# Kernel optimization log

Hardware: AMD Instinct MI355X
Metric: run time of the kernel (lower is better)

## Reference

```python
import jax, jax.numpy as jnp
from jax import lax
import numpy as np

D_MODEL = 1024
BATCH = 8
SEQ = 4096
DEPTH = 1
DEC_BATCH = 32
DEC_SEQ = 1
PAST_LEN = 16384

MIX_WIDTH = D_MODEL
DN_HEADS = 4
DN_DK = 128
DN_DV = 128
DN_QK = DN_HEADS * DN_DK
DN_V = DN_HEADS * DN_DV
CONV_CH = 2 * DN_QK + DN_V
CONV_W = 4
DN_CHUNK = 64
AT_HEADS = 8
AT_HEAD_DIM = 64
AT_WIDTH = AT_HEADS * AT_HEAD_DIM
BRANCHES = ((128, 1), (512, 4), (2048, 16))
WINDOW = 2048
D_FF = 4 * D_MODEL
IN_SIZES = (CONV_CH, DN_V, DN_HEADS, DN_HEADS, 3 * AT_WIDTH)
IN_DIM = CONV_CH + DN_V + 2 * DN_HEADS + 3 * AT_WIDTH
EPS = 1e-6


def rmsnorm(x, w):
    xf = x.astype(jnp.float32)
    y = xf * lax.rsqrt(jnp.mean(xf * xf, axis=-1, keepdims=True) + EPS) * w.astype(jnp.float32)
    return y.astype(x.dtype)


def l2norm(x):
    return x * lax.rsqrt(jnp.sum(x * x, axis=-1, keepdims=True) + EPS)


def alibi_slopes(n):
    return 2.0 ** (-8.0 * jnp.arange(1, n + 1, dtype=jnp.float32) / n)


def _to_chunks(a, nc):
    N, Tp, H = a.shape[:3]
    a = a.reshape((N, nc, DN_CHUNK, H) + a.shape[3:])
    return jnp.moveaxis(a, (1, 3), (0, 2))


def gated_delta(q, k, v, beta, g, state0):
    N, T, H, Dk = q.shape
    Dv = v.shape[-1]
    nc = -(-T // DN_CHUNK)
    Tp = nc * DN_CHUNK
    p4 = ((0, 0), (0, Tp - T), (0, 0), (0, 0))
    p3 = ((0, 0), (0, Tp - T), (0, 0))
    q = _to_chunks(jnp.pad(q, p4), nc)
    k = _to_chunks(jnp.pad(k, p4), nc)
    v = _to_chunks(jnp.pad(v, p4), nc)
    beta = _to_chunks(jnp.pad(beta, p3), nc)
    g = _to_chunks(jnp.pad(g, p3), nc)
    gc = jnp.cumsum(g, axis=-1)
    ci = jnp.arange(DN_CHUNK)
    incl = ci[:, None] >= ci[None, :]
    strict = ci[:, None] > ci[None, :]
    decay = jnp.exp(jnp.where(incl, gc[..., :, None] - gc[..., None, :], -jnp.inf))
    kb = k * beta[..., None]
    m = jnp.where(strict, jnp.einsum('...ik,...jk->...ij', kb, k) * decay, 0.0)
    a = m + jnp.eye(DN_CHUNK, dtype=m.dtype)
    rhs = jnp.concatenate([v * beta[..., None], kb * jnp.exp(gc)[..., None]], axis=-1)
    sol = lax.linalg.triangular_solve(a, rhs, left_side=True, lower=True, unit_diagonal=True)
    u, w = sol[..., :Dv], sol[..., Dv:]
    qk = jnp.where(incl, jnp.einsum('...ik,...jk->...ij', q, k) * decay, 0.0)

    def step(S, inp):
        qc, kc, uc, wc, qkc, gcc = inp
        v_new = uc - jnp.einsum('nhck,nhkv->nhcv', wc, S)
        o = (jnp.einsum('nhck,nhkv->nhcv', qc * jnp.exp(gcc)[..., None], S)
             + jnp.einsum('nhij,nhjv->nhiv', qkc, v_new))
        gl = gcc[..., -1]
        S = (S * jnp.exp(gl)[..., None, None]
             + jnp.einsum('nhck,nhcv->nhkv', kc * jnp.exp(gl[..., None] - gcc)[..., None], v_new))
        return S, o

    state, o = lax.scan(step, state0, (q, k, u, w, qk, gc))
    o = jnp.moveaxis(o, (0, 2), (1, 3)).reshape(N, Tp, H, Dv)[:, :T]
    return o, state


def banded_attention(q, k, v, slopes, dil, band):
    N, L, H, Dh = q.shape
    nb = L // band
    qb = q.reshape(N, nb, band, H, Dh)
    pad = ((0, 0), (band, 0), (0, 0), (0, 0))
    kp = jnp.pad(k, pad).reshape(N, nb + 1, band, H, Dh)
    vp = jnp.pad(v, pad).reshape(N, nb + 1, band, H, Dh)
    kw = jnp.concatenate([kp[:, :-1], kp[:, 1:]], axis=2)
    vw = jnp.concatenate([vp[:, :-1], vp[:, 1:]], axis=2)
    s = jnp.einsum('nbqhd,nbkhd->nbhqk', qb, kw).astype(jnp.float32) * (AT_HEAD_DIM ** -0.5)
    qi = jnp.arange(band)[:, None] + band
    kj = jnp.arange(2 * band)[None, :]
    dist = qi - kj
    blk = jnp.arange(nb)[:, None, None]
    mask = (dist >= 0)[None] & (dist <= band)[None] & (blk * band + kj[None] - band >= 0)
    bias = -slopes[:, None, None] * (dil * dist).astype(jnp.float32)[None]
    s = jnp.where(mask[None, :, None], s + bias[None, None], -jnp.inf)
    lse = jax.nn.logsumexp(s, axis=-1)
    p = jnp.exp(s - lse[..., None])
    o = jnp.einsum('nbhqk,nbkhd->nbqhd', p, vw.astype(jnp.float32))
    return o.reshape(N, L, H, Dh), jnp.swapaxes(lse, 2, 3).reshape(N, L, H)


def combine_branches(outs, lses):
    wts = jax.nn.softmax(jnp.stack(lses, axis=0), axis=0)
    return jnp.einsum('gnth,gnthd->nthd', wts, jnp.stack(outs, axis=0))


def dilated_attn_prompt(q, k, v, slopes):
    N, T, H, Dh = q.shape
    outs, lses = [], []
    for win, dil in BRANCHES:
        band = win // dil
        span = dil * band
        Tp = -(-T // span) * span
        Q = Tp // dil

        def to_res(a):
            a = jnp.pad(a, ((0, 0), (0, Tp - T), (0, 0), (0, 0)))
            return a.reshape(N, Q, dil, H, Dh).transpose(0, 2, 1, 3, 4).reshape(N * dil, Q, H, Dh)

        o, lse = banded_attention(to_res(q), to_res(k), to_res(v), slopes, dil, band)
        o = o.reshape(N, dil, Q, H, Dh).transpose(0, 2, 1, 3, 4).reshape(N, Tp, H, Dh)[:, :T]
        lse = lse.reshape(N, dil, Q, H).transpose(0, 2, 1, 3).reshape(N, Tp, H)[:, :T]
        outs.append(o)
        lses.append(lse)
    return combine_branches(outs, lses)


def dilated_attn_sample(q, kc, vc, L, slopes):
    T = q.shape[1]
    outs, lses = [], []
    for win, dil in BRANCHES:
        band = win // dil
        r = jnp.arange(band + 1)
        idx = L + jnp.arange(T)[:, None] - r[None, :] * dil
        valid = idx >= 0
        idxc = jnp.maximum(idx, 0)
        kg = kc[:, idxc]
        vg = vc[:, idxc]
        s = jnp.einsum('nthd,ntrhd->nthr', q, kg).astype(jnp.float32) * (AT_HEAD_DIM ** -0.5)
        s = s - slopes[:, None] * (r * dil).astype(jnp.float32)[None, :]
        s = jnp.where(valid[None, :, None, :], s, -jnp.inf)
        lse = jax.nn.logsumexp(s, axis=-1)
        p = jnp.exp(s - lse[..., None])
        outs.append(jnp.einsum('nthr,ntrhd->nthd', p, vg.astype(jnp.float32)))
        lses.append(lse)
    return combine_branches(outs, lses)


def mixer(h, conv_prev, ssm_prev, kbuf, vbuf, w_in, conv_w, a_log, dt_bias, dn_norm, w_out, prompt):
    N, T, _ = h.shape
    proj = h @ w_in
    offs = [int(o) for o in np.cumsum(IN_SIZES)[:-1]]
    dn_qkv, dn_z, dn_b, dn_a, at_qkv = jnp.split(proj, offs, axis=-1)

    xc = jnp.concatenate([conv_prev.astype(dn_qkv.dtype), dn_qkv], axis=1)
    y = xc[:, 0:T] * conv_w[0]
    for i in range(1, CONV_W):
        y = y + xc[:, i:i + T] * conv_w[i]
    y = jax.nn.silu(y).astype(jnp.float32)
    conv_new = xc[:, T:]
    qd, kd, vd = jnp.split(y, [DN_QK, 2 * DN_QK], axis=-1)
    qd = l2norm(qd.reshape(N, T, DN_HEADS, DN_DK)) * (DN_DK ** -0.5)
    kd = l2norm(kd.reshape(N, T, DN_HEADS, DN_DK))
    vd = vd.reshape(N, T, DN_HEADS, DN_DV)
    beta = jax.nn.sigmoid(dn_b.astype(jnp.float32))
    g = -jnp.exp(a_log.astype(jnp.float32)) * jax.nn.softplus(dn_a.astype(jnp.float32) + dt_bias.astype(jnp.float32))
    od, ssm_new = gated_delta(qd, kd, vd, beta, g, ssm_prev.astype(jnp.float32))
    od = od * lax.rsqrt(jnp.mean(od * od, axis=-1, keepdims=True) + EPS) * dn_norm.astype(jnp.float32)
    od = od * jax.nn.silu(dn_z.astype(jnp.float32).reshape(N, T, DN_HEADS, DN_DV))
    od = od.reshape(N, T, DN_V).astype(h.dtype)

    qa, ka, va = [a.reshape(N, T, AT_HEADS, AT_HEAD_DIM) for a in jnp.split(at_qkv, 3, axis=-1)]
    slopes = alibi_slopes(AT_HEADS)
    if prompt:
        oa = dilated_attn_prompt(qa, ka, va, slopes)
        keep = min(WINDOW, T)
        k_new, v_new = ka[:, T - keep:], va[:, T - keep:]
    else:
        L = kbuf.shape[1]
        kc = jnp.concatenate([kbuf.astype(ka.dtype), ka], axis=1)
        vc = jnp.concatenate([vbuf.astype(va.dtype), va], axis=1)
        oa = dilated_attn_sample(qa, kc, vc, L, slopes)
        keep = min(WINDOW, L + T)
        k_new, v_new = kc[:, L + T - keep:], vc[:, L + T - keep:]
    oa = oa.reshape(N, T, AT_WIDTH).astype(h.dtype)

    out = jnp.concatenate([od, oa], axis=-1) @ w_out
    return out, conv_new, ssm_new.astype(h.dtype), k_new, v_new


def forward_group(x, conv_st, ssm_st, k_st, v_st, ln_mix, w_in, dn_conv_w, dn_a_log, dn_dt_bias,
                  dn_norm, w_out, ln_ffn, w_ffn_up, w_ffn_down, ln_final, prompt):
    N = x.shape[0]
    convs, ssms, ks, vs = [], [], [], []
    for l in range(DEPTH):
        if prompt:
            conv_prev = jnp.zeros((N, CONV_W - 1, CONV_CH), x.dtype)
            ssm_prev = jnp.zeros((N, DN_HEADS, DN_DK, DN_DV), jnp.float32)
            kb = None
            vb = None
        else:
            conv_prev, ssm_prev, kb, vb = conv_st[l], ssm_st[l], k_st[l], v_st[l]
        h = rmsnorm(x, ln_mix[l])
        mix, c_new, s_new, k_new, v_new = mixer(h, conv_prev, ssm_prev, kb, vb, w_in[l], dn_conv_w[l],
                                                dn_a_log[l], dn_dt_bias[l], dn_norm[l], w_out[l], prompt)
        x = x + mix
        h = rmsnorm(x, ln_ffn[l])
        x = x + jnp.square(jax.nn.relu(h @ w_ffn_up[l])) @ w_ffn_down[l]
        convs.append(c_new)
        ssms.append(s_new)
        ks.append(k_new)
        vs.append(v_new)
    y = rmsnorm(x, ln_final)
    return y, jnp.stack(convs), jnp.stack(ssms), jnp.stack(ks), jnp.stack(vs)


def setup_inputs(seed: int = 0) -> dict:
    key = jax.random.key(seed)
    ks = jax.random.split(key, 18)
    f32 = jnp.float32
    nrm = jax.random.normal
    buf = min(WINDOW, PAST_LEN)
    dt = jnp.exp(jax.random.uniform(ks[10], (DEPTH, DN_HEADS), f32, minval=np.log(1e-3), maxval=np.log(1e-1)))
    return {
        'x_prompt': nrm(ks[0], (BATCH, SEQ, D_MODEL), f32),
        'x_sample': nrm(ks[1], (DEC_BATCH, DEC_SEQ, D_MODEL), f32),
        'state_conv': nrm(ks[2], (DEPTH, DEC_BATCH, CONV_W - 1, CONV_CH), f32),
        'state_ssm': 0.05 * nrm(ks[3], (DEPTH, DEC_BATCH, DN_HEADS, DN_DK, DN_DV), f32),
        'cache_win_k': nrm(ks[4], (DEPTH, DEC_BATCH, buf, AT_HEADS, AT_HEAD_DIM), f32),
        'cache_win_v': nrm(ks[5], (DEPTH, DEC_BATCH, buf, AT_HEADS, AT_HEAD_DIM), f32),
        'ln_mix': 1.0 + 0.02 * nrm(ks[6], (DEPTH, D_MODEL), f32),
        'w_in': nrm(ks[7], (DEPTH, D_MODEL, IN_DIM), f32) * D_MODEL ** -0.5,
        'dn_conv_w': nrm(ks[8], (DEPTH, CONV_W, CONV_CH), f32) * CONV_W ** -0.5,
        'dn_a_log': jnp.log(jax.random.uniform(ks[9], (DEPTH, DN_HEADS), f32, minval=1.0, maxval=16.0)),
        'dn_dt_bias': dt + jnp.log(-jnp.expm1(-dt)),
        'dn_norm': 1.0 + 0.02 * nrm(ks[11], (DEPTH, DN_DV), f32),
        'w_out': nrm(ks[12], (DEPTH, MIX_WIDTH, D_MODEL), f32) * MIX_WIDTH ** -0.5,
        'ln_ffn': 1.0 + 0.02 * nrm(ks[13], (DEPTH, D_MODEL), f32),
        'w_ffn_up': nrm(ks[14], (DEPTH, D_MODEL, D_FF), f32) * D_MODEL ** -0.5,
        'w_ffn_down': nrm(ks[15], (DEPTH, D_FF, D_MODEL), f32) * D_FF ** -0.5,
        'ln_final': 1.0 + 0.02 * nrm(ks[16], (D_MODEL,), f32),
    }

# ... rest of the reference not shown
```

## Files before the change

### kernel.hip

```cpp
#include <hip/hip_runtime.h>
#include <cstdio>
#include <cstdint>
namespace pg8 {
#define PG8_LAS __attribute__((address_space(3)))
typedef unsigned short bf16_t;
typedef short bf16x8 __attribute__((ext_vector_type(8)));
typedef float f32x4 __attribute__((ext_vector_type(4)));
typedef unsigned u32x4 __attribute__((ext_vector_type(4)));
constexpr int BM = 256, BK = 64, HALF = 128, HTB = HALF * BK * 2  , STAGE_BYTES = 8 * HTB, NXCD = 8, WGM = 8;

__host__ __device__ __forceinline__ int lds_byte(int r, int c) { const int st = (r >> 4) * 2 + (c >> 5), rr = r & 15, cc = c & 31, ob = rr * 64 + cc * 2; return st * 1024 + (ob ^ (((ob >> 9) & 1) << 5)); }
__host__ __device__ __forceinline__ void stage_rc(int b, int& R, int& C) { const int st = b / 1024, sb = b % 1024, swz = sb ^ (((sb >> 9) & 1) << 5); R = (st >> 1) * 16 + swz / 64; C = (st & 1) * 32 + (swz % 64) / 2; }
__host__ __device__ __forceinline__ int perm32(int rho) { const int n = rho >> 4, i = rho & 15; return 8 * (i >> 2) + 4 * n + (i & 3); }

struct Unit { int pm, pn; };
struct Gemm { const bf16_t* A; const bf16_t* Bt; int M, N, K; };

struct StaticOrder {
    int nM, nN, nwg, G, c;
    __host__ __device__ void init(int M, int N, int G_, int c_) { nM = M / BM; nN = N / BM; nwg = nM * nN; G = G_; c = c_; }
    __host__ __device__ bool next(int i, Unit& u) const {
        const long L = (long)i * G + c; if (L >= nwg) return false;
        int wgid = (int)L; { const int q = nwg / NXCD, r = nwg % NXCD, xcd = wgid % NXCD, off = wgid / NXCD; wgid = (xcd < r ? xcd * (q + 1) : r * (q + 1) + (xcd - r) * q) + off; }
        const int nig = WGM * nN, gid = wgid / nig, fm = gid * WGM, gsz = (nM - fm) < WGM ? (nM - fm) : WGM;
// ... 484 lines not shown
    lsum += __shfl_xor(lsum, 16); lsum += __shfl_xor(lsum, 32);
    f32x4_t o[4];
#pragma unroll
    for (int dt = 0; dt < 4; ++dt) o[dt] = (f32x4_t){0.f, 0.f, 0.f, 0.f};
    const int q4 = (lane & 15) >> 2, p4 = lane & 3;
#pragma unroll
    for (int pp = 0; pp < 5; ++pp) { const int t0 = 2 * pp, t1 = (pp < 4) ? 2 * pp + 1 : 8;
        u32x4 pb; pb.x = pkbf(sc[t0][0], sc[t0][1]); pb.y = pkbf(sc[t0][2], sc[t0][3]);
        if (pp < 4) { pb.z = pkbf(sc[t1][0], sc[t1][1]); pb.w = pkbf(sc[t1][2], sc[t1][3]); } else { pb.z = 0u; pb.w = 0u; }
        const int r0 = 16 * (w + t0) + 4 * G + q4, r1 = 16 * (w + t1) + 4 * G + q4;
        const int s0 = ((r0 >> 1) & 3) << 1, s1 = ((r1 >> 1) & 3) << 1;
#pragma unroll
        for (int dt = 0; dt < 4; ++dt) { const int c = 2 * dt + (p4 >> 1);
            const s16x4 lo = tr16(Vs + r0 * 128 + 16 * (c ^ s0) + 8 * (p4 & 1)), hi = tr16(Vs + r1 * 128 + 16 * (c ^ s1) + 8 * (p4 & 1));
            const bf16x8 vf = {lo[0], lo[1], lo[2], lo[3], hi[0], hi[1], hi[2], hi[3]};
            o[dt] = __builtin_amdgcn_mfma_f32_16x16x32_bf16(vf, __builtin_bit_cast(bf16x8, pb), o[dt], 0, 0, 0); } }
    const float inv = __builtin_amdgcn_rcpf(lsum);
#pragma unroll
    for (int dt = 0; dt < 4; ++dt) { u32x2 ov; ov.x = pkbf(o[dt][0] * inv, o[dt][1] * inv); ov.y = pkbf(o[dt][2] * inv, o[dt][3] * inv);
        *(u32x2*)(OG + qrow * 512 + a.h * 64 + 16 * dt + 4 * G) = ov; }
    if (G == 0) LSE[qrow * 8 + a.h] = mx + __builtin_amdgcn_logf(lsum);
}
__device__ __forceinline__ void attn_phase(Ctx& C, int n_items, int first, int stride) {
    int it = first; if (it >= n_items) return;
    AttnPre P; AttnItem cur = attn_decode(it);
    attn_prefetch(C, cur, P);
    int par = 0;
    for (;;) {
        LAS unsigned char* buf = C.lds + par * 65536;
        attn_stage(buf, P, C.tid);
        const bf16x8 qf0 = P.q0, qf1 = P.q1;
        __syncthreads();
        const int nit = it + stride; AttnItem nxt = cur;
        if (nit < n_items) { nxt = attn_decode(nit); attn_prefetch(C, nxt, P); }
        attn_compute(C, cur, buf, qf0, qf1);
        if (nit >= n_items) break;
        it = nit; cur = nxt; par ^= 1;
    }
    __syncthreads();
}

__device__ __forceinline__ void smp_delta_item(Ctx& C, int item) {
    const int b = item >> 2, hd = item & 3, tid = C.tid;
    const float* SPROJ = WSP(float, WS_SPROJ) + (size_t)b * NIN; const float* SG = WSP(float, WS_SGATE) + b * 8;
    LAS float* L = (LAS float*)C.lds;
    LAS float* yq = L; LAS float* yk = L + 128; LAS float* yv = L + 256; LAS float* red = L + 384; LAS float* pk = L + 512; LAS float* pq = L + 1024; LAS float* ob = L + 1536;
    if (tid < 384) { const int which = tid >> 7, c = tid & 127; const int ch = which * 512 + hd * 128 + c;
        const float s0 = C.st_conv[((size_t)b * 3 + 0) * CONV_CH + ch], s1 = C.st_conv[((size_t)b * 3 + 1) * CONV_CH + ch], s2 = C.st_conv[((size_t)b * 3 + 2) * CONV_CH + ch], xn = SPROJ[ch];
        const float y = s0 * C.conv_w[ch] + s1 * C.conv_w[CONV_CH + ch] + s2 * C.conv_w[2 * CONV_CH + ch] + xn * C.conv_w[3 * CONV_CH + ch];
        L[tid] = siluf(y);
        float* sc = C.out + O_SCONV + (size_t)b * 3 * CONV_CH; sc[ch] = s1; sc[CONV_CH + ch] = s2; sc[2 * CONV_CH + ch] = xn; }
    __syncthreads();
    if (tid < 192) { const int wv = tid >> 6, lane = tid & 63;
        const float a0 = (wv == 1 ? yk : yq)[lane], a1 = (wv == 1 ? yk : yq)[lane + 64], b0 = (wv == 0 ? yq : yk)[lane], b1 = (wv == 0 ? yq : yk)[lane + 64];
        const float s = wave_sum(a0 * b0 + a1 * b1); if (lane == 0) red[wv] = s; }
    __syncthreads();
    const float rq = rsqrtf(red[0] + EPS) * 0.08838834764831845f, rk = rsqrtf(red[1] + EPS);
    const float qk = red[2] * rq * rk;
    const float beta = SG[hd], gdec = __expf(SG[4 + hd]);
    const int v = tid & 127, kq = tid >> 7;
    const float* S0 = C.st_ssm + ((size_t)(b * 4 + hd) * DK + 32 * kq) * DV + v;
    float sreg[32]; float aks = 0.f, aqs = 0.f;
#pragma unroll
    for (int k = 0; k < 32; ++k) { sreg[k] = S0[(size_t)k * DV]; aks += yk[32 * kq + k] * sreg[k]; aqs += yq[32 * kq + k] * sreg[k]; }
    pk[kq * 128 + v] = aks; pq[kq * 128 + v] = aqs;
    __syncthreads();
    const float kS = ((pk[v] + pk[128 + v]) + (pk[256 + v] + pk[384 + v])) * rk, qS = ((pq[v] + pq[128 + v]) + (pq[256 + v] + pq[384 + v])) * rq;
    const float vnew = beta * (yv[v] - gdec * kS);
    const float o = gdec * qS + qk * vnew;
    float* S1 = C.out + O_SSSM + ((size_t)(b * 4 + hd) * DK + 32 * kq) * DV + v;
#pragma unroll
    for (int k = 0; k < 32; ++k) S1[(size_t)k * DV] = gdec * sreg[k] + (yk[32 * kq + k] * rk) * vnew;
    if (kq == 0) ob[v] = o;
    __syncthreads();
    if (tid < 64) { const float s = wave_sum(ob[tid] * ob[tid] + ob[tid + 64] * ob[tid + 64]); if (tid == 0) red[4] = s; }
    __syncthreads();
    if (tid < 128) { const float rs = rsqrtf(red[4] * (1.f / DV) + EPS); const float z = SPROJ[CONV_CH + hd * 128 + tid];
        const float r = ob[tid] * rs * C.dn_norm[tid] * siluf(z);
        WSP(bf16_t, WS_SMIX)[(size_t)b * D + hd * 128 + tid] = (bf16_t)(pkbf(r, 0.f) & 0xffffu); }
    __syncthreads();
}

__device__ __forceinline__ void smp_attn_task(Ctx& C, int task) {
    const int half = task & 1, g = (task >> 1) % 3, bh = task / 6, b = bh >> 3, h = bh & 7, lane = C.lane, sub = lane & 15, grp = lane >> 4;
    const int dil = g == 0 ? 1 : (g == 1 ? 4 : 16), r0 = 1 + 64 * half + grp;
    const f32x4 qq = ((const f32x4*)(WSP(float, WS_SPROJ) + (size_t)b * NIN + 2048 + h * 64))[sub];
    const size_t rowb = ((size_t)b * WIN * ATH + h) * ATD;
    f32x4 kv[16], vv[16];
#pragma unroll
    for (int i = 0; i < 16; ++i) kv[i] = ((const f32x4*)(C.ck + rowb + (size_t)(WIN - (r0 + 4 * i) * dil) * (ATH * ATD)))[sub];
#pragma unroll
    for (int i = 0; i < 16; ++i) vv[i] = ((const f32x4*)(C.cv + rowb + (size_t)(WIN - (r0 + 4 * i) * dil) * (ATH * ATD)))[sub];
    const float slope = exp2f(-(float)(h + 1)) * LOG2E;
    float sc[16], m = -3.0e38f;
#pragma unroll
    for (int i = 0; i < 16; ++i) { float d = (qq.x * kv[i].x + qq.y * kv[i].y) + (qq.z * kv[i].z + qq.w * kv[i].w);
        d += __shfl_xor(d, 1); d += __shfl_xor(d, 2); d += __shfl_xor(d, 4); d += __shfl_xor(d, 8);
        sc[i] = d * QSCALE - slope * (float)((r0 + 4 * i) * dil); m = fmaxf(m, sc[i]); }
    m = fmaxf(m, __shfl_xor(m, 16)); m = fmaxf(m, __shfl_xor(m, 32));
    float l = 0.f; f32x4 o = {0.f, 0.f, 0.f, 0.f};
#pragma unroll
    for (int i = 0; i < 16; ++i) { const float p = exp2f(sc[i] - m); l += p; o += vv[i] * p; }
    l += __shfl_xor(l, 16); l += __shfl_xor(l, 32);
    o.x += __shfl_xor(o.x, 16); o.y += __shfl_xor(o.y, 16); o.z += __shfl_xor(o.z, 16); o.w += __shfl_xor(o.w, 16);
    o.x += __shfl_xor(o.x, 32); o.y += __shfl_xor(o.y, 32); o.z += __shfl_xor(o.z, 32); o.w += __shfl_xor(o.w, 32);
    float* P = WSP(float, WS_SATT) + (size_t)task * 66;
    if (grp == 0) { P[2 + 4 * sub] = o.x; P[3 + 4 * sub] = o.y; P[4 + 4 * sub] = o.z; P[5 + 4 * sub] = o.w; }
    if (lane == 0) { P[0] = m; P[1] = l; }
}
__device__ __forceinline__ void smp_attn_merge(Ctx& C, int bh) {
    const int b = bh >> 3, h = bh & 7, lane = C.lane;
    const float* SPROJ = WSP(float, WS_SPROJ) + (size_t)b * NIN;
    const float s0 = wave_sum(SPROJ[2048 + h * 64 + lane] * SPROJ[2560 + h * 64 + lane]) * QSCALE;
    const float* P = WSP(float, WS_SATT) + (size_t)bh * 6 * 66;
    float mx = s0;
#pragma unroll
    for (int t = 0; t < 6; ++t) mx = fmaxf(mx, P[t * 66]);
    const float w0 = 3.f * exp2f(s0 - mx);
    float l = w0, o = w0 * SPROJ[3072 + h * 64 + lane];
#pragma unroll
    for (int t = 0; t < 6; ++t) { const float w = exp2f(P[t * 66] - mx); l += w * P[t * 66 + 1]; o += w * P[t * 66 + 2 + lane]; }
    WSP(bf16_t, WS_SMIX)[(size_t)b * D + 512 + h * 64 + lane] = (bf16_t)(pkbf(o / l, 0.f) & 0xffffu);
}

__device__ __forceinline__ void smp_window_copy(Ctx& C, int part, int nparts) {
    const float* SPROJ = WSP(float, WS_SPROJ);
    const size_t total = (size_t)2 * SB * WIN * 128;
    for (size_t blk = (size_t)part * (8 * NTHREADS); blk < total; blk += (size_t)nparts * (8 * NTHREADS)) {
        f32x4 val[8];
#pragma unroll
        for (int u = 0; u < 8; ++u) { const size_t idx = blk + u * NTHREADS + C.tid;
            const int c4 = (int)(idx & 127); const size_t rowi = idx >> 7; const int jrow = (int)(rowi & (WIN - 1)); const int b = (int)((rowi >> 11) & 31); const int kv = (int)(rowi >> 16);
            if (jrow < WIN - 1) val[u] = __builtin_nontemporal_load((const f32x4*)(kv ? C.cv : C.ck) + ((size_t)b * WIN + jrow + 1) * 128 + c4);
            else val[u] = *(const f32x4*)(SPROJ + (size_t)b * NIN + (kv ? 3072 : 2560) + 4 * c4); }
#pragma unroll
        for (int u = 0; u < 8; ++u) { const size_t idx = blk + u * NTHREADS + C.tid;
            const int c4 = (int)(idx & 127); const size_t rowi = idx >> 7; const int jrow = (int)(rowi & (WIN - 1)); const int b = (int)((rowi >> 11) & 31); const int kv = (int)(rowi >> 16);
            __builtin_nontemporal_store(val[u], (f32x4*)(C.out + (kv ? O_SWV : O_SWK)) + ((size_t)b * WIN + jrow) * 128 + c4); }
    }
}

constexpr int PL_KN = 0, PL_VV = 33792, PL_QB = 67584, PL_MM = 84992, PL_WB = 102400, PL_SM = 119808, PL_TD = 121856;
__device__ __forceinline__ LAS unsigned char* opaque_lds(LAS unsigned char* p) { unsigned v = (unsigned)(uintptr_t)p; asm volatile("" : "+v"(v)); return (LAS unsigned char*)(uintptr_t)v; }
__device__ __forceinline__ bf16x8 ld_f32x8_as_bf16(const LAS float* p) { const f32x4 a = *(const LAS f32x4*)p, b = *(const LAS f32x4*)(p + 4);
    u32x4 o; o.x = pkbf(a.x, a.y); o.y = pkbf(a.z, a.w); o.z = pkbf(b.x, b.y); o.w = pkbf(b.z, b.w); return __builtin_bit_cast(bf16x8, o); }

struct PrepPre { u32x4 r[11]; float be, g; };
__device__ __forceinline__ void prep_prefetch(Ctx& C, int item, PrepPre& P) {
    const int c = item & 63, hd = (item >> 6) & 3, n = item >> 8, tid = C.tid; const size_t seq0 = (size_t)n * SEQ;
    if (tid < 384) { const int cg = tid % 48, seg = tid / 48, which = cg >> 4, c8 = cg & 15; const int chb = which * 512 + hd * 128 + 8 * c8;
        const bf16_t* PRE = WSP(bf16_t, WS_PRE);
#pragma unroll
        for (int rr = 0; rr < 11; ++rr) { const int t = 64 * c + 8 * seg + rr - 3; u32x4 v = {0u, 0u, 0u, 0u};
            if (t >= 0) v = *(const u32x4*)(PRE + (seq0 + t) * CONV_CH + chb);
            P.r[rr] = v; }
    } else if (C.wave == 6) { const size_t row = seq0 + 64 * c + C.lane; P.be = WSP(float, WS_BETA)[row * 4 + hd]; P.g = WSP(float, WS_GG)[row * 4 + hd]; }
}
__device__ __forceinline__ void gdn_prep_item(Ctx& C, int item, PrepPre& P, int next_item) {
    const int c = item & 63, hd = (item >> 6) & 3, n = item >> 8;
    const int tid = C.tid, lane = C.lane, wave = C.wave;
    const size_t seq0 = (size_t)n * SEQ;
    LAS unsigned char* L0 = opaque_lds(C.lds);
    LAS float* KN = (LAS float*)(L0 + PL_KN); LAS float* VV = (LAS float*)(L0 + PL_VV); LAS bf16_t* QB = (LAS bf16_t*)(L0 + PL_QB);
    LAS float* MM = (LAS float*)(L0 + PL_MM); LAS bf16_t* WB = (LAS bf16_t*)(L0 + PL_WB); LAS float* SM = (LAS float*)(L0 + PL_SM);
    LAS float* s_beta = SM; LAS float* s_gc = SM + 64; LAS float* s_egc = SM + 128; LAS float* s_ekd = SM + 192; LAS float* s_bw = SM + 256; LAS float* TD = (LAS float*)(L0 + PL_TD);
    unsigned char* img = C.ws + WS_GDN + (size_t)item * GDN_CHUNK_BYTES;
    if (tid < 384) {
        const int cg = tid % 48, seg = tid / 48, which = cg >> 4, c8 = cg & 15; const int chb = which * 512 + hd * 128 + 8 * c8;
        float cw[4][8];
#pragma unroll
        for (int i = 0; i < 4; ++i) { const f32x4 a = *(const f32x4*)(C.conv_w + i * CONV_CH + chb), b = *(const f32x4*)(C.conv_w + i * CONV_CH + chb + 4);
            cw[i][0] = a.x; cw[i][1] = a.y; cw[i][2] = a.z; cw[i][3] = a.w; cw[i][4] = b.x; cw[i][5] = b.y; cw[i][6] = b.z; cw[i][7] = b.w; }
        float xr[11][8];
#pragma unroll
        for (int rr = 0; rr < 11; ++rr) { const u32x4 v = P.r[rr];
            xr[rr][0] = bflo(v.x); xr[rr][1] = bfhi(v.x); xr[rr][2] = bflo(v.y); xr[rr][3] = bfhi(v.y); xr[rr][4] = bflo(v.z); xr[rr][5] = bfhi(v.z); xr[rr][6] = bflo(v.w); xr[rr][7] = bfhi(v.w); }
#pragma unroll
        for (int tt = 0; tt < 8; ++tt) { float y[8]; float ss = 0.f;
#pragma unroll
            for (int e = 0; e < 8; ++e) { const float a = (xr[tt][e] * cw[0][e] + xr[tt + 1][e] * cw[1][e]) + (xr[tt + 2][e] * cw[2][e] + xr[tt + 3][e] * cw[3][e]); y[e] = siluf(a); ss += y[e] * y[e]; }
            ss += __shfl_xor(ss, 1); ss += __shfl_xor(ss, 2); ss += __shfl_xor(ss, 4); ss += __shfl_xor(ss, 8);
            const int row = 8 * seg + tt;
            if (which == 0) { const float sc = rsqrtf(ss + EPS) * 0.08838834764831845f;
                u32x4 o; o.x = pkbf(y[0] * sc, y[1] * sc); o.y = pkbf(y[2] * sc, y[3] * sc); o.z = pkbf(y[4] * sc, y[5] * sc); o.w = pkbf(y[6] * sc, y[7] * sc);
                *(LAS u32x4*)(QB + row * 136 + 8 * c8) = o; }
            else { const float sc = which == 1 ? rsqrtf(ss + EPS) : 1.f; LAS float* dst = (which == 1 ? KN : VV) + row * 132 + 8 * c8;
                *(LAS f32x4*)dst = (f32x4){y[0] * sc, y[1] * sc, y[2] * sc, y[3] * sc}; *(LAS f32x4*)(dst + 4) = (f32x4){y[4] * sc, y[5] * sc, y[6] * sc, y[7] * sc}; } }
    } else if (wave == 6) {
        const float be = P.be; float x = P.g;
#pragma unroll
// ... 161 lines not shown
        for (int i = 0; i < 6; ++i) G0[i] = *(const LAS bf16x8*)(fQK + i * 1024);
        SC_PIN();
#pragma unroll
        for (int k4 = 0; k4 < 4; ++k4) { const bf16x8 sb = pack8(S[2 + (k4 >> 1)], k4 & 1);
            O[0] = __builtin_amdgcn_mfma_f32_32x32x16_bf16(G1[k4], sb, O[0], 0, 0, 0); O[1] = __builtin_amdgcn_mfma_f32_32x32x16_bf16(G1[4 + k4], sb, O[1], 0, 0, 0); }
        SC_PIN(); SC_RD(G1, fKD, 0); SC_PIN();
        bf16x8 Yb[2][2];
#pragma unroll
        for (int yt = 0; yt < 2; ++yt) { Yb[yt][0] = pack8(Y[yt], 0); Yb[yt][1] = pack8(Y[yt], 1); }
        O[0] = __builtin_amdgcn_mfma_f32_32x32x16_bf16(G0[0], Yb[0][0], O[0], 0, 0, 0); O[0] = __builtin_amdgcn_mfma_f32_32x32x16_bf16(G0[1], Yb[0][1], O[0], 0, 0, 0);
#pragma unroll
        for (int kk = 0; kk < 4; ++kk) O[1] = __builtin_amdgcn_mfma_f32_32x32x16_bf16(G0[2 + kk], Yb[kk >> 1][kk & 1], O[1], 0, 0, 0);
        SC_PIN(); SC_RD(G0, fKD, 8); SC_PIN();
        const float egl = __uint_as_float(__builtin_amdgcn_readlane(eglv, c));
#pragma unroll
        for (int a = 0; a < 2; ++a) {
#pragma unroll
            for (int e = 0; e < 16; ++e) S[a][e] *= egl;
#pragma unroll
            for (int kk = 0; kk < 4; ++kk) S[a] = __builtin_amdgcn_mfma_f32_32x32x16_bf16(G1[a * 4 + kk], Yb[kk >> 1][kk & 1], S[a], 0, 0, 0); }
        { LAS bf16_t* stg = (LAS bf16_t*)(L0 + SC_STG) + (4 * lh) * 128 + wave * 32 + lr;
#pragma unroll
          for (int rt = 0; rt < 2; ++rt)
#pragma unroll
            for (int e = 0; e < 16; ++e) stg[(32 * rt + (e & 3) + 8 * (e >> 2)) * 128] = (bf16_t)(pkbf(O[rt][e], 0.f) & 0xffffu); }
        SC_BAR();
#pragma unroll
        for (int a = 2; a < 4; ++a) {
#pragma unroll
            for (int e = 0; e < 16; ++e) S[a][e] *= egl;
#pragma unroll
            for (int kk = 0; kk < 4; ++kk) S[a] = __builtin_amdgcn_mfma_f32_32x32x16_bf16(G0[(a - 2) * 4 + kk], Yb[kk >> 1][kk & 1], S[a], 0, 0, 0); }
        SC_BAR();
#undef SC_RD
#undef SC_RD_H
      }
      { const int r = lane & 31, hh = lane >> 5;
        float* ps = C.out + O_PSSM + ((size_t)item * DK + 4 * hh) * DV + wave * 32 + r;
#pragma unroll
        for (int a = 0; a < 4; ++a)
#pragma unroll
            for (int e = 0; e < 16; ++e) ps[(size_t)(32 * a + (e & 3) + 8 * (e >> 2)) * DV] = S[a][e]; }
    } else {
      u32x4 RA0[8], RB0[10], RA1[8], RB1[10];
#define SC_LD_A(RA, cidx, LN) do { const int cc_ = (cidx) < NCH ? (cidx) : NCH - 1; const unsigned char* g_ = base + (size_t)cc_ * GDN_CHUNK_BYTES + (LN) * 16 + w4 * 1024; \
        _Pragma("unroll") for (int q_ = 0; q_ < 4; ++q_) RA[q_] = *(const u32x4*)(g_ + GI_NW + q_ * 4096); \
        _Pragma("unroll") for (int q_ = 0; q_ < 4; ++q_) RA[4 + q_] = *(const u32x4*)(g_ + GI_U + q_ * 4096); } while (0)
#define SC_LD_B(RB, cidx, LN) do { const int cc_ = (cidx) < NCH ? (cidx) : NCH - 1; const unsigned char* g_ = base + (size_t)cc_ * GDN_CHUNK_BYTES + (LN) * 16 + w4 * 1024; \
        _Pragma("unroll") for (int q_ = 0; q_ < 10; ++q_) RB[q_] = *(const u32x4*)(g_ + GI_QG + q_ * 4096); } while (0)
#define SC_ST_A(RA, slot, LN) do { LAS unsigned char* la_ = L0 + (slot) * SC_SLOTA + w4 * 1024 + (LN) * 16; \
        _Pragma("unroll") for (int q_ = 0; q_ < 4; ++q_) *(LAS u32x4*)(la_ + q_ * 4096) = RA[q_]; \
        _Pragma("unroll") for (int q_ = 0; q_ < 4; ++q_) *(LAS u32x4*)(la_ + 16384 + q_ * 4096) = RA[4 + q_]; } while (0)
#define SC_ST_B(RB, slot, LN) do { LAS unsigned char* lb_ = L0 + SC_B0 + (slot) * SC_SLOTB + w4 * 1024 + (LN) * 16; \
        _Pragma("unroll") for (int q_ = 0; q_ < 10; ++q_) { if (q_ < 4) *(LAS u32x4*)(lb_ + q_ * 4096) = RB[q_]; else if (q_ == 4) { if (w4 < 2) *(LAS u32x4*)(lb_ + q_ * 4096) = RB[q_]; } else *(LAS u32x4*)(lb_ + q_ * 4096 - 2048) = RB[q_]; } } while (0)
#define SC_OUT(cidx, LN) do { const LAS unsigned char* st_ = L0 + SC_STG + w4 * 4096 + (LN) * 16; \
        bf16_t* op_ = ORAW + ((size_t)n * SEQ + 64 * (cidx) + 16 * w4 + ((LN) >> 4)) * 512 + hd * 128 + ((LN) & 15) * 8; \
        _Pragma("unroll") for (int q_ = 0; q_ < 4; ++q_) *(u32x4*)(op_ + (size_t)(4 * q_) * 512) = *(const LAS u32x4*)(st_ + q_ * 1024); } while (0)
      SC_LD_A(RA0, 0, lane); SC_LD_B(RB0, 0, lane); SC_LD_A(RA1, 1, lane); SC_LD_B(RB1, 1, lane);
      SC_ST_A(RA0, 0, lane); SC_ST_B(RB0, 0, lane); SC_ST_A(RA1, 1, lane);
      SC_LD_A(RA0, 2, lane); SC_LD_B(RB0, 2, lane); SC_LD_A(RA1, 3, lane);
      SC_BAR();
      for (int c2 = 0; c2 < NCH; c2 += 2) {
        int ln = lane; asm volatile("" : "+v"(ln));
        SC_BAR(); SC_OUT(c2, ln); SC_ST_B(RB1, 1, ln); SC_LD_B(RB1, c2 + 3, ln);
        SC_BAR(); SC_ST_A(RA0, 0, ln); SC_LD_A(RA0, c2 + 4, ln);
        SC_BAR(); SC_OUT(c2 + 1, ln); SC_ST_B(RB0, 0, ln); SC_LD_B(RB0, c2 + 4, ln);
        SC_BAR(); SC_ST_A(RA1, 1, ln); SC_LD_A(RA1, c2 + 5, ln);
      }
#undef SC_LD_A
#undef SC_LD_B
#undef SC_ST_A
#undef SC_ST_B
#undef SC_OUT
    }
    VM_WAIT();
    __syncthreads();
#undef SC_BAR
#undef SC_PIN
}

__device__ __forceinline__ void p2_mixprep(Ctx& C) {
    constexpr int N_PREP = NB * NHD * NCH, N_SD = SB * NHD, N_SA = SB * ATH * 6 / NWAVES;
    for (int it = C.bid; it < N_SD; it += C.G) smp_delta_item(C, it);
    for (int it = C.G - 1 - C.bid; it < N_SA; it += C.G) { const int b = it / 6, gh = it % 6;
        smp_attn_task(C, ((b * ATH + C.wave) * 3 + (gh >> 1)) * 2 + (gh & 1)); }
    __syncthreads();
    { PrepPre P; if (C.bid < N_PREP) prep_prefetch(C, C.bid, P);
      for (int it = C.bid; it < N_PREP; it += C.G) gdn_prep_item(C, it, P, it + C.G < N_PREP ? it + C.G : -1); }
}
__device__ __forceinline__ void p3_scan(Ctx& C) {
    constexpr int N_SCAN = NB * NHD, N_ATT = NB * ATH * 96;
    if (C.bid < N_SCAN) gdn_scan_item(C, C.bid);
    else { const int part = C.bid - N_SCAN, np = C.G - N_SCAN;
        if ((part >> 3) & 1) { attn_phase(C, N_ATT, part, np); late_weight_copies(C, part, np); smp_window_copy(C, part, np); }
        else { late_weight_copies(C, part, np); smp_window_copy(C, part, np); attn_phase(C, N_ATT, part, np); } }
}

__device__ __forceinline__ void p4_combine(Ctx& C) {
    const int gw = C.bid * NWAVES + C.wave, NGW = C.G * NWAVES, lane = C.lane;
    const bf16_t* ORAW = WSP(bf16_t, WS_ORAW); const bf16_t* Z = WSP(bf16_t, WS_Z);
    const bf16_t* O1 = WSP(bf16_t, WS_O1); const bf16_t* O2 = WSP(bf16_t, WS_O2); const bf16_t* O3 = WSP(bf16_t, WS_O3);
    float nw[8];
#pragma unroll
    for (int e = 0; e < 8; ++e) nw[e] = C.dn_norm[(8 * lane + e) & 127];
    const float* LSE = WSP(float, WS_LSE); bf16_t* MIX = WSP(bf16_t, WS_MIX);
    for (int bh = gw; bh < SB * ATH; bh += NGW) smp_attn_merge(C, bh);
    for (int row = gw; row < M; row += NGW) {
        { const u32x4 ov = *(const u32x4*)(ORAW + (size_t)row * 512 + 8 * lane), zv = *(const u32x4*)(Z + (size_t)row * 512 + 8 * lane);
          float o[8], z[8];
          o[0] = bflo(ov.x); o[1] = bfhi(ov.x); o[2] = bflo(ov.y); o[3] = bfhi(ov.y); o[4] = bflo(ov.z); o[5] = bfhi(ov.z); o[6] = bflo(ov.w); o[7] = bfhi(ov.w);
          z[0] = bflo(zv.x); z[1] = bfhi(zv.x); z[2] = bflo(zv.y); z[3] = bfhi(zv.y); z[4] = bflo(zv.z); z[5] = bfhi(zv.z); z[6] = bflo(zv.w); z[7] = bfhi(zv.w);
          float s = 0.f;
#pragma unroll
          for (int e = 0; e < 8; ++e) s += o[e] * o[e];
          s += __shfl_xor(s, 1); s += __shfl_xor(s, 2); s += __shfl_xor(s, 4); s += __shfl_xor(s, 8);
          const float rs = rsqrtf(s * (1.f / DV) + EPS);
          float r[8];
#pragma unroll
          for (int e = 0; e < 8; ++e) r[e] = o[e] * rs * nw[e] * siluf(z[e]);
          u32x4 w; w.x = pkbf(r[0], r[1]); w.y = pkbf(r[2], r[3]); w.z = pkbf(r[4], r[5]); w.w = pkbf(r[6], r[7]);
          *(u32x4*)(MIX + (size_t)row * D + 8 * lane) = w; }
        const int h = lane >> 3;
        const float l1 = LSE[(size_t)row * 8 + h], l2 = LSE[(size_t)(M + row) * 8 + h], l3 = LSE[(size_t)(2 * M + row) * 8 + h];
        const float mx = fmaxf(l1, fmaxf(l2, l3));
        float w1 = exp2f(l1 - mx), w2 = exp2f(l2 - mx), w3 = exp2f(l3 - mx); const float inv = 1.f / (w1 + w2 + w3); w1 *= inv; w2 *= inv; w3 *= inv;
        const u32x4 a = *(const u32x4*)(O1 + (size_t)row * 512 + 8 * lane), b = *(const u32x4*)(O2 + (size_t)row * 512 + 8 * lane), c = *(const u32x4*)(O3 + (size_t)row * 512 + 8 * lane);
        u32x4 q;
        q.x = pkbf(w1 * bflo(a.x) + w2 * bflo(b.x) + w3 * bflo(c.x), w1 * bfhi(a.x) + w2 * bfhi(b.x) + w3 * bfhi(c.x));
        q.y = pkbf(w1 * bflo(a.y) + w2 * bflo(b.y) + w3 * bflo(c.y), w1 * bfhi(a.y) + w2 * bfhi(b.y) + w3 * bfhi(c.y));
        q.z = pkbf(w1 * bflo(a.z) + w2 * bflo(b.z) + w3 * bflo(c.z), w1 * bfhi(a.z) + w2 * bfhi(b.z) + w3 * bfhi(c.z));
        q.w = pkbf(w1 * bflo(a.w) + w2 * bflo(b.w) + w3 * bflo(c.w), w1 * bfhi(a.w) + w2 * bfhi(b.w) + w3 * bfhi(c.w));
        *(u32x4*)(MIX + (size_t)row * D + 512 + 8 * lane) = q;
    }
}

struct EpiOut {
    static constexpr bool PERM = true, AFTER_DRAIN = false;
    const float* x; float* x1; bf16_t* x1b; float* ssq;
    __device__ __forceinline__ void operator()(const f32x4 (&acc)[2][2][4][2], const pg8::Unit& u, int wr, int wc, int fr, int fq) const {
        const int row0 = u.pm * 256 + wr * 64 + fr, col0 = u.pn * 256 + wc * 32 + 8 * fq;
#pragma unroll
        for (int ai = 0; ai < 2; ++ai)
#pragma unroll
            for (int m = 0; m < 4; ++m) { const int r = row0 + ai * 128 + m * 16; float s = 0.f;
#pragma unroll
                for (int bj = 0; bj < 2; ++bj) { const size_t off = (size_t)r * D + col0 + bj * 128;
                    const f32x4 v0 = *(const f32x4*)(x + off) + acc[ai][bj][m][0], v1 = *(const f32x4*)(x + off + 4) + acc[ai][bj][m][1];
                    u32x4 w; w.x = pkbf(v0[0], v0[1]); w.y = pkbf(v0[2], v0[3]); w.z = pkbf(v1[0], v1[1]); w.w = pkbf(v1[2], v1[3]);
                    *(u32x4*)(x1b + off) = w;
                    s += (v0[0] * v0[0] + v0[1] * v0[1]) + (v0[2] * v0[2] + v0[3] * v0[3]) + (v1[0] * v1[0] + v1[1] * v1[1]) + (v1[2] * v1[2] + v1[3] * v1[3]); }
                s += __shfl_xor(s, 16); s += __shfl_xor(s, 32);
                if (fq == 0) ssq[(size_t)r * 16 + u.pn * 4 + wc] = s; }
    }
};
__device__ __forceinline__ void p5_outproj(Ctx& C) {
    pg8::Gemm g{WSP(bf16_t, WS_MIX), WSP(bf16_t, WS_WOUT), M, D, D}; pg8::StaticOrder S; S.init(M, D, C.G, C.bid);
    EpiOut E{C.x, C.out + O_Y, WSP(bf16_t, WS_X1B), WSP(float, WS_SSQ1)};
    pg8::gemm_phase<EpiOut, pg8::StaticOrder, true, true>(C.lds, g, S, E);
    float* XS1 = WSP(float, WS_XS1); const float* xs = C.xs;
    const ALoadBf16 AL{WSP(bf16_t, WS_SMIX), D};
    auto Ep = [XS1, xs](int row, int col, float v) { XS1[row * D + col] = xs[row * D + col] + v; };
    for (int it = C.bid; it < D / 32; it += C.G) sgemm32_item(it * 32, D, WSP(bf16_t, WS_WOUT), AL, Ep, (LAS float*)C.lds, C.tid);
}

struct EpiUp {
    static constexpr bool PERM = true, AFTER_DRAIN = false;
    bf16_t* H; const float* ssq; int rowoff;
    __device__ __forceinline__ void operator()(const f32x4 (&acc)[2][2][4][2], const pg8::Unit& u, int wr, int wc, int fr, int fq) const {
        const int row0 = rowoff + u.pm * 256 + wr * 64 + fr, col0 = u.pn * 256 + wc * 32 + 8 * fq;
#pragma unroll
        for (int ai = 0; ai < 2; ++ai)
// ... 173 lines not shown
```

Measured before the change: 1.270 ms.

## Remap decode attention to one key per lane and stagger tasks into prep

The decode dilated-attention task now gives each lane a whole key row instead of splitting a key across 16 lanes. The full dot product is computed per lane, and a transpose-style butterfly reduces the 64-wide output so each lane ends with one output element. The scheduling of these tasks in the mix-prep phase is also changed: each block's first task is deferred by a slot-dependent number of prep items, spreading the attention loads over time instead of issuing them all at once. The per-lane approach needs many more registers (a 64-float accumulator), which may reduce occupancy, and the new interleaving makes the phase schedule more complex.

Result: no change. 1.258 ms (-0.9%).

```diff
diff --git a/kernel.hip b/kernel.hip
--- a/kernel.hip
+++ b/kernel.hip
@@ -590,30 +590,31 @@
 }
 
 __device__ __forceinline__ void smp_attn_task(Ctx& C, int task) {
-    const int half = task & 1, g = (task >> 1) % 3, bh = task / 6, b = bh >> 3, h = bh & 7, lane = C.lane, sub = lane & 15, grp = lane >> 4;
-    const int dil = g == 0 ? 1 : (g == 1 ? 4 : 16), r0 = 1 + 64 * half + grp;
-    const f32x4 qq = ((const f32x4*)(WSP(float, WS_SPROJ) + (size_t)b * NIN + 2048 + h * 64))[sub];
-    const size_t rowb = ((size_t)b * WIN * ATH + h) * ATD;
+    const int half = task & 1, g = (task >> 1) % 3, bh = task / 6, b = bh >> 3, h = bh & 7, lane = C.lane;
+    const int dil = g == 0 ? 1 : (g == 1 ? 4 : 16), r = 1 + 64 * half + lane;
+    const float* q = WSP(float, WS_SPROJ) + (size_t)b * NIN + 2048 + h * 64;
+    const size_t off = (((size_t)b * WIN + (WIN - r * dil)) * ATH + h) * ATD;
     f32x4 kv[16], vv[16];
 #pragma unroll
-    for (int i = 0; i < 16; ++i) kv[i] = ((const f32x4*)(C.ck + rowb + (size_t)(WIN - (r0 + 4 * i) * dil) * (ATH * ATD)))[sub];
-#pragma unroll
-    for (int i = 0; i < 16; ++i) vv[i] = ((const f32x4*)(C.cv + rowb + (size_t)(WIN - (r0 + 4 * i) * dil) * (ATH * ATD)))[sub];
-    const float slope = exp2f(-(float)(h + 1)) * LOG2E;
-    float sc[16], m = -3.0e38f;
-#pragma unroll
-    for (int i = 0; i < 16; ++i) { float d = (qq.x * kv[i].x + qq.y * kv[i].y) + (qq.z * kv[i].z + qq.w * kv[i].w);
-        d += __shfl_xor(d, 1); d += __shfl_xor(d, 2); d += __shfl_xor(d, 4); d += __shfl_xor(d, 8);
-        sc[i] = d * QSCALE - slope * (float)((r0 + 4 * i) * dil); m = fmaxf(m, sc[i]); }
-    m = fmaxf(m, __shfl_xor(m, 16)); m = fmaxf(m, __shfl_xor(m, 32));
-    float l = 0.f; f32x4 o = {0.f, 0.f, 0.f, 0.f};
-#pragma unroll
-    for (int i = 0; i < 16; ++i) { const float p = exp2f(sc[i] - m); l += p; o += vv[i] * p; }
-    l += __shfl_xor(l, 16); l += __shfl_xor(l, 32);
-    o.x += __shfl_xor(o.x, 16); o.y += __shfl_xor(o.y, 16); o.z += __shfl_xor(o.z, 16); o.w += __shfl_xor(o.w, 16);
-    o.x += __shfl_xor(o.x, 32); o.y += __shfl_xor(o.y, 32); o.z += __shfl_xor(o.z, 32); o.w += __shfl_xor(o.w, 32);
+    for (int i = 0; i < 16; ++i) kv[i] = ((const f32x4*)(C.ck + off))[i];
+#pragma unroll
+    for (int i = 0; i < 16; ++i) vv[i] = ((const f32x4*)(C.cv + off))[i];
+    float s = 0.f;
+#pragma unroll
+    for (int i = 0; i < 16; ++i) { const f32x4 qq = ((const f32x4*)q)[i]; s += (qq.x * kv[i].x + qq.y * kv[i].y) + (qq.z * kv[i].z + qq.w * kv[i].w); }
+    s = s * QSCALE - exp2f(-(float)(h + 1)) * LOG2E * (float)(r * dil);
+    float m = s;
+#pragma unroll
+    for (int o = 1; o < 64; o <<= 1) m = fmaxf(m, __shfl_xor(m, o));
+    const float p = exp2f(s - m); const float l = wave_sum(p);
+    float a[64];
+#pragma unroll
+    for (int i = 0; i < 16; ++i) { a[4 * i] = p * vv[i].x; a[4 * i + 1] = p * vv[i].y; a[4 * i + 2] = p * vv[i].z; a[4 * i + 3] = p * vv[i].w; }
+#define TRED(W, BIT) { const bool hi_ = (lane & BIT) != 0; _Pragma("unroll") for (int i = 0; i < W; ++i) { const float keep = hi_ ? a[i + W] : a[i], send = hi_ ? a[i] : a[i + W]; a[i] = keep + __shfl_xor(send, BIT); } }
+    TRED(32, 32) TRED(16, 16) TRED(8, 8) TRED(4, 4) TRED(2, 2) TRED(1, 1)
+#undef TRED
     float* P = WSP(float, WS_SATT) + (size_t)task * 66;
-    if (grp == 0) { P[2 + 4 * sub] = o.x; P[3 + 4 * sub] = o.y; P[4 + 4 * sub] = o.z; P[5 + 4 * sub] = o.w; }
+    P[2 + lane] = a[0];
     if (lane == 0) { P[0] = m; P[1] = l; }
 }
 __device__ __forceinline__ void smp_attn_merge(Ctx& C, int bh) {
@@ -941,11 +942,17 @@
 __device__ __forceinline__ void p2_mixprep(Ctx& C) {
     constexpr int N_PREP = NB * NHD * NCH, N_SD = SB * NHD, N_SA = SB * ATH * 6 / NWAVES;
     for (int it = C.bid; it < N_SD; it += C.G) smp_delta_item(C, it);
-    for (int it = C.G - 1 - C.bid; it < N_SA; it += C.G) { const int b = it / 6, gh = it % 6;
-        smp_attn_task(C, ((b * ATH + C.wave) * 3 + (gh >> 1)) * 2 + (gh & 1)); }
-    __syncthreads();
-    { PrepPre P; if (C.bid < N_PREP) prep_prefetch(C, C.bid, P);
-      for (int it = C.bid; it < N_PREP; it += C.G) gdn_prep_item(C, it, P, it + C.G < N_PREP ? it + C.G : -1); }
+    const int a0 = C.G - 1 - C.bid, slot = a0 < N_SA ? (a0 & 7) : -1;
+    for (int it = a0 + C.G; it < N_SA; it += C.G) smp_attn_task(C, it * NWAVES + C.wave);
+    if (slot == 0) smp_attn_task(C, a0 * NWAVES + C.wave);
+    __syncthreads();
+    { PrepPre P; int it = C.bid;
+      if (it < N_PREP) prep_prefetch(C, it, P);
+      if (slot > 0) {
+          for (int k = 0; it < N_PREP && k < slot; it += C.G, ++k) gdn_prep_item(C, it, P, (k + 1 < slot && it + C.G < N_PREP) ? it + C.G : -1);
+          smp_attn_task(C, a0 * NWAVES + C.wave);
+          if (it < N_PREP) prep_prefetch(C, it, P); }
+      for (; it < N_PREP; it += C.G) gdn_prep_item(C, it, P, it + C.G < N_PREP ? it + C.G : -1); }
 }
 __device__ __forceinline__ void p3_scan(Ctx& C) {
     constexpr int N_SCAN = NB * NHD, N_ATT = NB * ATH * 96;
```
